# Kernel optimization log

Hardware: AMD Instinct MI355X
Metric: run time of the kernel (lower is better)

## Reference

```python
"""Two layers of a hybrid diffusion / flow-matching backbone over latent tokens with an un-noised context prefix.

Each layer: adaLN-modulated RMSNorm -> parallel head groups (bidirectional multi-scale retention |
bidirectional gated linear attention) that share one combined input projection and one output projection ->
gated residual; adaLN-modulated RMSNorm -> squared-ReLU MLP -> gated residual. Context tokens pass through the
same weights, are modulated by c_ctx, and read only context; each latent scan starts from the final context
state of the same direction.

Inputs:  x (BATCH, SEQ, D_MODEL), c (BATCH, D_MODEL), ctx (BATCH, CTX_LEN, D_MODEL), c_ctx (D_MODEL,),
         per-layer weights stacked on a leading DEPTH axis.
Output:  (BATCH, SEQ, D_MODEL) latent stream after the final RMSNorm.
"""
import jax
import jax.numpy as jnp
from jax import lax
import numpy as np

D_MODEL = 1024
BATCH = 8
SEQ = 4096
DEPTH = 2

GRID_W = 64
CTX_LEN = 256
N_RET_HEADS = 4
RET_HEAD_DIM = 128
N_GLA_HEADS = 4
GLA_KEY_DIM = 64
GLA_VAL_DIM = 128
GLA_GATE_RANK = 16
GLA_GATE_NORM = 16.0
D_FF = 4 * D_MODEL
CHUNK = 64
ROPE_BASE = 10000.0
LN2 = 0.6931471805599453
EPS = 1e-6

RET_W = N_RET_HEADS * RET_HEAD_DIM
GLA_K = N_GLA_HEADS * GLA_KEY_DIM
GLA_V = N_GLA_HEADS * GLA_VAL_DIM
MIX_W = RET_W + GLA_V
IN_SPLITS = (RET_W, RET_W, RET_W, RET_W, GLA_K, GLA_K, GLA_V, GLA_V, GLA_GATE_RANK, GLA_GATE_RANK)
IN_W = 4 * RET_W + 2 * GLA_K + 2 * GLA_V + 2 * GLA_GATE_RANK


def rmsnorm(x, g):
    xf = x.astype(jnp.float32)
    y = xf * lax.rsqrt(jnp.mean(xf * xf, axis=-1, keepdims=True) + EPS)
    return (y * g.astype(jnp.float32)).astype(x.dtype)


def head_layernorm(o):
    of = o.astype(jnp.float32)
    mu = jnp.mean(of, axis=-1, keepdims=True)
    var = jnp.mean(jnp.square(of - mu), axis=-1, keepdims=True)
    return ((of - mu) * lax.rsqrt(var + EPS)).astype(o.dtype)


def modulate(h, shift, scale):
    return h * (1.0 + scale) + shift


def to_heads(t, n_heads):
    b, l, _ = t.shape
    return t.reshape(b, l, n_heads, -1).transpose(0, 2, 1, 3)


def from_heads(t):
    b, h, l, d = t.shape
    return t.transpose(0, 2, 1, 3).reshape(b, l, h * d)


def grid_positions(n_rows):
    row = jnp.repeat(jnp.arange(n_rows), GRID_W).astype(jnp.float32)
    col = jnp.tile(jnp.arange(GRID_W), n_rows).astype(jnp.float32)
    return row, col


def rotary_2d(t, row_pos, col_pos):
    d = t.shape[-1]
    half = d // 2
    nf = half // 2
    inv = ROPE_BASE ** (-jnp.arange(nf, dtype=jnp.float32) / nf)

    def rot(u, p):
        ang = p[:, None] * inv[None, :]
        cos, sin = jnp.cos(ang), jnp.sin(ang)
        u1, u2 = u[..., :nf], u[..., nf:]
        return jnp.concatenate([u1 * cos - u2 * sin, u1 * sin + u2 * cos], axis=-1)

    tf = t.astype(jnp.float32)
    out = jnp.concatenate([rot(tf[..., :half], row_pos), rot(tf[..., half:], col_pos)], axis=-1)
    return out.astype(t.dtype)


def chunked_gated_linear_attention(q, k, v, log_a, s0, strict):
    """Chunkwise-recurrent gated linear attention.
    State: S_t = diag(a_t) S_{t-1} + k_t^T v_t.
    inclusive: o_t = q_t S_t ; strict: o_t = (q_t * a_t) S_{t-1}.
    q, k (B,H,L,dk); v (B,H,L,dv); log_a (B,H,L,dg) with dg in {1, dk}; s0 (B,H,dk,dv).
    """
    b_, h_, l_, _ = q.shape
    dv = v.shape[-1]
    n_chunks = l_ // CHUNK
    f32 = jnp.float32

    def blocks(t):
        return t.astype(f32).reshape(b_, h_, n_chunks, CHUNK, t.shape[-1]).transpose(2, 0, 1, 3, 4)

    qs, ks, vs, gs = blocks(q), blocks(k), blocks(v), blocks(log_a)
    mask = jnp.tril(jnp.ones((CHUNK, CHUNK), dtype=bool), -1 if strict else 0)

    def step(s, blk):
        qc, kc, vc, gc = blk
        cum = jnp.cumsum(gc, axis=-2)
        cum_last = cum[..., -1:, :]
        q_dec = qc * jnp.exp(cum)
        k_inv = kc * jnp.exp(-cum)
        k_end = kc * jnp.exp(cum_last - cum)
        scores = jnp.where(mask, jnp.einsum('bhtd,bhsd->bhts', q_dec, k_inv), 0.0)
        o = jnp.einsum('bhts,bhsv->bhtv', scores, vc) + jnp.einsum('bhtd,bhdv->bhtv', q_dec, s)
        s_new = jnp.exp(cum_last[..., 0, :])[..., :, None] * s + jnp.einsum('bhsd,bhsv->bhdv', k_end, vc)
        return s_new, o

    s_fin, o = lax.scan(step, s0.astype(f32), (qs, ks, vs, gs))
    o = o.transpose(1, 2, 0, 3, 4).reshape(b_, h_, l_, dv)
    return o.astype(v.dtype), s_fin


def bidirectional_scan(lat_in, ctx_in):
    """Forward (inclusive) + backward (strict) scans; context scans start from zero state and read only
    context; each latent scan starts from the final context state of its own direction."""
    q, k, v, a_f, a_b = lat_in
    cq, ck, cv, ca_f, ca_b = ctx_in
    b_, h_, _, dk = q.shape
    dv = v.shape[-1]
    zero = jnp.zeros((b_, h_, dk, dv), jnp.float32)

    def flip(t):
        return jnp.flip(t, axis=2)

    c_f, s_f = chunked_gated_linear_attention(cq, ck, cv, ca_f, zero, False)
    x_f, _ = chunked_gated_linear_attention(q, k, v, a_f, s_f, False)
    c_b, s_b = chunked_gated_linear_attention(flip(cq), flip(ck), flip(cv), flip(ca_b), zero, True)
    x_b, _ = chunked_gated_linear_attention(flip(q), flip(k), flip(v), flip(a_b), s_b, True)
    return x_f + flip(x_b), c_f + flip(c_b)


def project_in(h, w_in):
    offsets = np.cumsum(np.array(IN_SPLITS))[:-1].tolist()
    return jnp.split(h @ w_in, offsets, axis=-1)


def gla_log_gate(d, up, ub):
    return jax.nn.log_sigmoid((d @ up + ub).astype(jnp.float32)) / GLA_GATE_NORM


def hybrid_mixer(h, hc, w_in, ret_decay, gate_up, gate_b, gla_norm_g, row_pos, col_pos, need_ctx):
    lat = project_in(h, w_in)
    cx = project_in(hc, w_in)
    log_gamma = jnp.log1p(-jnp.exp(ret_decay.astype(jnp.float32)))

    def retention_inputs(parts, rotate):
        q = to_heads(parts[0], N_RET_HEADS) * (RET_HEAD_DIM ** -0.5)
        k = to_heads(parts[1], N_RET_HEADS)
        if rotate:
            q = rotary_2d(q, row_pos, col_pos)
            k = rotary_2d(k, row_pos, col_pos)
        v = to_heads(parts[2], N_RET_HEADS)
        shape = q.shape[:3] + (1,)
        a_f = jnp.broadcast_to(log_gamma[0][None, :, None, None], shape)
        a_b = jnp.broadcast_to(log_gamma[1][None, :, None, None], shape)
        return q, k, v, a_f, a_b

    def gla_inputs(parts):
        q = to_heads(parts[4], N_GLA_HEADS) * (GLA_KEY_DIM ** -0.5)
        k = to_heads(parts[5], N_GLA_HEADS)
        v = to_heads(parts[6], N_GLA_HEADS)
        a_f = to_heads(gla_log_gate(parts[8], gate_up[0], gate_b[0]), N_GLA_HEADS)
        a_b = to_heads(gla_log_gate(parts[9], gate_up[1], gate_b[1]), N_GLA_HEADS)
        return q, k, v, a_f, a_b

    r_lat, r_ctx = bidirectional_scan(retention_inputs(lat, True), retention_inputs(cx, False))
    g_lat, g_ctx = bidirectional_scan(gla_inputs(lat), gla_inputs(cx))

    def merge(r, g, parts):
        ret = from_heads(head_layernorm(r)) * jax.nn.silu(parts[3])
        gla = from_heads(rmsnorm(g, gla_norm_g)) * jax.nn.silu(parts[7])
        return jnp.concatenate([ret, gla], axis=-1)

    y_lat = merge(r_lat, g_lat, lat)
    y_ctx = merge(r_ctx, g_ctx, cx) if need_ctx else None
    return y_lat, y_ctx


def squared_relu_mlp(h, w1, w2):
    return jnp.square(jax.nn.relu(h @ w1)) @ w2


def setup_inputs(seed: int = 0) -> dict:
    key = jax.random.key(seed)
    ks = jax.random.split(key, 17)
    f32 = jnp.float32

    def nrm(k, shape, s):
        return jax.random.normal(k, shape, f32) * s

    heads = jnp.arange(N_RET_HEADS, dtype=f32)
    base = jnp.stack([-(5.0 + heads) * LN2, -(5.5 + heads) * LN2], axis=0)
    ret_decay = base[None] + nrm(ks[8], (DEPTH, 2, N_RET_HEADS), 0.01)
    return {
        'x': nrm(ks[0], (BATCH, SEQ, D_MODEL), 1.0),
        'c': nrm(ks[1], (BATCH, D_MODEL), 1.0),
        'ctx': nrm(ks[2], (BATCH, CTX_LEN, D_MODEL), 1.0),
        'c_ctx': nrm(ks[3], (D_MODEL,), 1.0),
        'ada_w': nrm(ks[4], (DEPTH, D_MODEL, 6 * D_MODEL), 0.5 * D_MODEL ** -0.5),
        'ada_b': nrm(ks[5], (DEPTH, 6 * D_MODEL), 0.02),
        'norm1_g': 1.0 + nrm(ks[6], (DEPTH, D_MODEL), 0.02),
        'w_in': nrm(ks[7], (DEPTH, D_MODEL, IN_W), D_MODEL ** -0.5),
        'ret_decay': ret_decay,
        'gla_gate_up': nrm(ks[9], (DEPTH, 2, GLA_GATE_RANK, GLA_K), GLA_GATE_RANK ** -0.5),
        'gla_gate_b': nrm(ks[10], (DEPTH, 2, GLA_K), 0.1),
        'gla_norm_g': 1.0 + nrm(ks[11], (DEPTH, GLA_VAL_DIM), 0.02),
        'w_out': nrm(ks[12], (DEPTH, MIX_W, D_MODEL), MIX_W ** -0.5),
        'norm2_g': 1.0 + nrm(ks[13], (DEPTH, D_MODEL), 0.02),
        'w_mlp1': nrm(ks[14], (DEPTH, D_MODEL, D_FF), D_MODEL ** -0.5),
        'w_mlp2': nrm(ks[15], (DEPTH, D_FF, D_MODEL), D_FF ** -0.5),
        'final_g': 1.0 + nrm(ks[16], (D_MODEL,), 0.02),
    }


def reference(x, c, ctx, c_ctx, ada_w, ada_b, norm1_g, w_in, ret_decay, gla_gate_up, gla_gate_b,
              gla_norm_g, w_out, norm2_g, w_mlp1, w_mlp2, final_g):
    n_rows = x.shape[1] // GRID_W
    row_pos, col_pos = grid_positions(n_rows)
    silu_c = jax.nn.silu(c)
    silu_cc = jax.nn.silu(c_ctx)
    for layer in range(DEPTH):
        need_ctx = layer < DEPTH - 1
        mod_x = silu_c @ ada_w[layer] + ada_b[layer]
        mod_c = silu_cc @ ada_w[layer] + ada_b[layer]
        sh1, sc1, g1, sh2, sc2, g2 = [m[:, None, :] for m in jnp.split(mod_x, 6, axis=-1)]
        csh1, csc1, cg1, csh2, csc2, cg2 = jnp.split(mod_c, 6, axis=-1)

        hx = modulate(rmsnorm(x, norm1_g[layer]), sh1, sc1)
        hc = modulate(rmsnorm(ctx, norm1_g[layer]), csh1, csc1)
        mx, mc = hybrid_mixer(hx, hc, w_in[layer], ret_decay[layer], gla_gate_up[layer], gla_gate_b[layer],
                              gla_norm_g[layer], row_pos, col_pos, need_ctx)
        x = x + g1 * (mx @ w_out[layer])
        hx = modulate(rmsnorm(x, norm2_g[layer]), sh2, sc2)
        x = x + g2 * squared_relu_mlp(hx, w_mlp1[layer], w_mlp2[layer])

        if need_ctx:
            ctx = ctx + cg1 * (mc @ w_out[layer])
            hc = modulate(rmsnorm(ctx, norm2_g[layer]), csh2, csc2)
            ctx = ctx + cg2 * squared_relu_mlp(hc, w_mlp1[layer], w_mlp2[layer])
    return rmsnorm(x, final_g)
```

## Files before the change

### kernel.hip

```cpp
#include <hip/hip_runtime.h>
#include <hip/hip_cooperative_groups.h>
#include <cstdio>
namespace cg = cooperative_groups;

#ifndef MULTI
#define MULTI 0
#endif

#define LAS __attribute__((address_space(3)))
typedef unsigned short bf16_t;
typedef short bf16x8 __attribute__((ext_vector_type(8)));
typedef float f32x4 __attribute__((ext_vector_type(4)));
typedef unsigned u32x2 __attribute__((ext_vector_type(2)));
typedef unsigned u32x4 __attribute__((ext_vector_type(4)));

constexpr int DM = 1024, NB = 8, SEQ = 4096, CTXL = 256, NLAT = NB * SEQ, NCTX = NB * CTXL, MTOT = NLAT + NCTX;
constexpr int INW = 3616, INWP = 3840, DFF = 4096;
constexpr int NPHASE = 18;
constexpr int LDS_BYTES = 131072;

constexpr size_t WS_WIN = 0;
constexpr size_t WS_WOUT = WS_WIN + (size_t)2 * INWP * DM * 2;
constexpr size_t WS_W1 = WS_WOUT + (size_t)2 * DM * DM * 2;
constexpr size_t WS_W2 = WS_W1 + (size_t)2 * DFF * DM * 2;
constexpr size_t WS_MOD = WS_W2 + (size_t)2 * DM * DFF * 2;
constexpr size_t WS_TAB = WS_MOD + (size_t)2 * 9 * 6 * DM * 4;
constexpr size_t WS_XCTX = WS_TAB + (size_t)2 * 2048 * 4;
constexpr size_t WS_H = WS_XCTX + (size_t)NCTX * DM * 4;
constexpr size_t WS_P = WS_H + (size_t)MTOT * DM * 2;
constexpr size_t WS_OB = WS_P + (size_t)MTOT * INW * 2;
constexpr size_t WS_END = WS_OB + (size_t)MTOT * DM * 2;
static_assert((size_t)MTOT * DFF * 2 <= WS_END - WS_P, "hmlp alias");
static_assert(WS_END <= (size_t)536870912, "ws");

struct Params {
    const float* x; const float* c; const float* ctx; const float* c_ctx; const float* ada_w; const float* ada_b; const float* norm1_g;
    const float* w_in; const float* ret_decay; const float* gate_up; const float* gate_b; const float* gla_norm_g; const float* w_out;
    const float* norm2_g; const float* w_mlp1; const float* w_mlp2; const float* final_g;
    float* out; unsigned char* ws; int ph_lo, ph_hi;
};

typedef float f32x2_t __attribute__((ext_vector_type(2)));
typedef __bf16 bf16x2_t __attribute__((ext_vector_type(2)));
__device__ __forceinline__ unsigned cvt_pk_bf16(float lo, float hi) { f32x2_t v = {lo, hi}; bf16x2_t b = __builtin_convertvector(v, bf16x2_t); return __builtin_bit_cast(unsigned, b); }
__device__ __forceinline__ bf16_t f2bf(float f) { return (bf16_t)(cvt_pk_bf16(f, 0.f) & 0xffffu); }
__device__ __forceinline__ float bf2f(short b) { return __uint_as_float(((unsigned)(unsigned short)b) << 16); }
__device__ __forceinline__ int otid() { int t = threadIdx.x; asm volatile("" : "+v"(t)); return t; }
__device__ __forceinline__ float silu_f(float v) { return v / (1.f + __expf(-v)); }

namespace pg8 {
constexpr int BM = 256, BK = 64, HALF = 128, HTB = HALF * BK * 2, STAGE_BYTES = 8 * HTB, NXCD = 8, WGM = 8;
__host__ __device__ __forceinline__ int lds_byte(int r, int c) { const int st = (r >> 4) * 2 + (c >> 5), rr = r & 15, cc = c & 31, ob = rr * 64 + cc * 2; return st * 1024 + (ob ^ (((ob >> 9) & 1) << 5)); }
__host__ __device__ __forceinline__ void stage_rc(int b, int& R, int& C) { const int st = b / 1024, sb = b % 1024, swz = sb ^ (((sb >> 9) & 1) << 5); R = (st >> 1) * 16 + swz / 64; C = (st & 1) * 32 + (swz % 64) / 2; }
__host__ __device__ __forceinline__ int perm32(int rho) { const int n = rho >> 4, i = rho & 15; return 8 * (i >> 2) + 4 * n + (i & 3); }
struct Unit { int pm, pn; };
struct Gemm { const bf16_t* A; const bf16_t* Bt; int M, N, K; };
struct StaticOrder {
    int nM, nN, nwg, G, c;
    __host__ __device__ void init(int M, int N, int G_, int c_) { nM = M / BM; nN = N / BM; nwg = nM * nN; G = G_; c = c_; }
    __host__ __device__ bool next(int i, Unit& u) const {
        const long L = (long)i * G + c; if (L >= nwg) return false;
        int wgid = (int)L; { const int q = nwg / NXCD, r = nwg % NXCD, xcd = wgid % NXCD, off = wgid / NXCD; wgid = (xcd < r ? xcd * (q + 1) : r * (q + 1) + (xcd - r) * q) + off; }
        const int nig = WGM * nN, gid = wgid / nig, fm = gid * WGM, gsz = (nM - fm) < WGM ? (nM - fm) : WGM;
        u.pm = fm + ((wgid % nig) % gsz); u.pn = (wgid % nig) / gsz; return true;
    }
    __device__ __forceinline__ void a_ready(const Unit&) const {}
    __device__ __forceinline__ void done(const Unit&) const {}
};

template <class Epi, class Sched>
__device__ __forceinline__ void gemm_phase(LAS unsigned char* lds, const Gemm g, const Sched& S, const Epi& E) {
    const int tid = otid(), wid = __builtin_amdgcn_readfirstlane(tid >> 6), lane = tid & 63, wr = wid >> 2, wc = wid & 3, fr = lane & 15, fq = lane >> 4;
    const int K = g.K, nt = K / BK;
    unsigned voffA[2], voffB[2];
#pragma unroll
    for (int i = 0; i < 2; ++i) { int R, C; stage_rc(tid * 16 + i * 8192, R, C); const int Rb = Epi::PERM ? ((R & ~31) + perm32(R & 31)) : R;
        voffA[i] = (unsigned)(R * K + C) * 2u; voffB[i] = (unsigned)(Rb * K + C) * 2u; }
    const size_t kstep = (size_t)(BK * 2);
    const size_t hstep = (size_t)HALF * K * 2;
    const size_t tstep = 2 * hstep;
    const unsigned ldsw = (unsigned)wid * 1024u;
    const int aoff = lds_byte(wr * 64 + fr, fq * 8), boff = lds_byte(wc * 32 + fr, fq * 8);
#define PG8_SA(b, h) (((b) * 2 + (h)) * HTB)
#define PG8_SB(b, h) ((4 + (b) * 2 + (h)) * HTB)
#define PG8_STAGE(bufoff, gbase, voff) do { _Pragma("unroll") for (int _i = 0; _i < 2; ++_i) \
        __builtin_amdgcn_global_load_lds((const unsigned*)((const char*)(gbase) + (voff)[_i]), (LAS unsigned*)(lds + (bufoff) + ldsw + _i * 8192), 16, 0, 0); } while (0)
#define PG8_LDA(dst, b, h) do { _Pragma("unroll") for (int m = 0; m < 4; ++m) _Pragma("unroll") for (int k = 0; k < 2; ++k) dst[m][k] = *(const LAS bf16x8*)(lds + PG8_SA(b, h) + aoff + m * 2048 + k * 1024); } while (0)
#define PG8_LDB(dst, b, h) do { _Pragma("unroll") for (int n = 0; n < 2; ++n) _Pragma("unroll") for (int k = 0; k < 2; ++k) dst[n][k] = *(const LAS bf16x8*)(lds + PG8_SB(b, h) + boff + n * 2048 + k * 1024); } while (0)
#define PG8_MMA(ai, bj, At, Bt) do { __builtin_amdgcn_s_setprio(1); _Pragma("unroll") for (int m = 0; m < 4; ++m) _Pragma("unroll") for (int n = 0; n < 2; ++n) _Pragma("unroll") for (int k = 0; k < 2; ++k) \
        acc[ai][bj][m][n] = __builtin_amdgcn_mfma_f32_16x16x32_bf16(Bt[n][k], At[m][k], acc[ai][bj][m][n], 0, 0, 0); __builtin_amdgcn_s_setprio(0); } while (0)
#define PG8_WAIT_V(n) asm volatile("s_waitcnt vmcnt(" #n ")" ::: "memory")
#define PG8_WAIT_L(n) asm volatile("s_waitcnt lgkmcnt(" #n ")" ::: "memory")
#define PG8_BAR __builtin_amdgcn_s_barrier()
#define PG8_SCHED __builtin_amdgcn_sched_barrier(0)
    Unit cur, nxt; int ui = 0;
    if (!S.next(0, cur)) return;
    f32x4 acc[2][2][4][2];
#pragma unroll
    for (int a = 0; a < 2; ++a)
#pragma unroll
        for (int b = 0; b < 2; ++b)
#pragma unroll
            for (int m = 0; m < 4; ++m)
#pragma unroll
                for (int n = 0; n < 2; ++n) acc[a][b][m][n] = (f32x4){0.f, 0.f, 0.f, 0.f};
    bf16x8 At[4][2], B0[2][2], B1[2][2];
    const char* cA = (const char*)g.A + (size_t)cur.pm * tstep; const char* cB = (const char*)g.Bt + (size_t)cur.pn * tstep;
    S.a_ready(cur);
    PG8_STAGE(PG8_SB(0, 0), cB, voffB); PG8_STAGE(PG8_SA(0, 0), cA, voffA); PG8_STAGE(PG8_SB(0, 1), cB + hstep, voffB); PG8_STAGE(PG8_SA(0, 1), cA + hstep, voffA);
    if (wr == 1) PG8_BAR;
    PG8_WAIT_V(4); PG8_BAR;
    PG8_STAGE(PG8_SB(1, 0), cB + kstep, voffB); PG8_STAGE(PG8_SA(1, 0), cA + kstep, voffA); PG8_STAGE(PG8_SB(1, 1), cB + hstep + kstep, voffB);
    PG8_WAIT_V(6); PG8_BAR;
    for (;;) {
        const bool has_next = S.next(ui + 1, nxt);
        const char* nA = has_next ? (const char*)g.A + (size_t)nxt.pm * tstep : cA; const char* nB = has_next ? (const char*)g.Bt + (size_t)nxt.pn * tstep : cB;
        for (int t = 0; t < nt; t += 2) {
            const bool last = (t == nt - 2);
            const char* a1 = cA + (size_t)(t + 1) * kstep;
            const char* a2 = last ? nA : cA + (size_t)(t + 2) * kstep; const char* b2 = last ? nB : cB + (size_t)(t + 2) * kstep;
            const char* a3 = a2 + kstep; const char* b3 = b2 + kstep;
            if (last && has_next) S.a_ready(nxt);
            PG8_LDB(B0, 0, 0); PG8_SCHED; PG8_LDA(At, 0, 0); PG8_STAGE(PG8_SA(1, 1), a1 + hstep, voffA);
            PG8_WAIT_L(8); PG8_BAR; PG8_WAIT_L(0); PG8_MMA(0, 0, At, B0); PG8_BAR; PG8_SCHED;
            PG8_LDB(B1, 0, 1); PG8_STAGE(PG8_SB(0, 0), b2, voffB);
            PG8_BAR; PG8_WAIT_L(0); PG8_MMA(0, 1, At, B1); PG8_BAR;
            PG8_LDA(At, 0, 1); PG8_STAGE(PG8_SA(0, 0), a2, voffA);
            PG8_BAR; PG8_WAIT_L(0); PG8_MMA(1, 0, At, B0); PG8_BAR; PG8_SCHED;
            PG8_STAGE(PG8_SB(0, 1), b2 + hstep, voffB);
            PG8_WAIT_V(6); PG8_BAR; PG8_MMA(1, 1, At, B1); PG8_BAR;
            PG8_LDB(B0, 1, 0); PG8_SCHED; PG8_LDA(At, 1, 0); PG8_STAGE(PG8_SA(0, 1), a2 + hstep, voffA);
            PG8_WAIT_L(8); PG8_BAR; PG8_WAIT_L(0); PG8_MMA(0, 0, At, B0); PG8_BAR; PG8_SCHED;
            PG8_LDB(B1, 1, 1); PG8_STAGE(PG8_SB(1, 0), b3, voffB);
            PG8_BAR; PG8_WAIT_L(0); PG8_MMA(0, 1, At, B1); PG8_BAR;
            PG8_LDA(At, 1, 1); PG8_STAGE(PG8_SA(1, 0), a3, voffA);
            PG8_BAR; PG8_WAIT_L(0); PG8_MMA(1, 0, At, B0); PG8_BAR; PG8_SCHED;
            PG8_STAGE(PG8_SB(1, 1), b3 + hstep, voffB);
            PG8_WAIT_V(6); PG8_BAR; PG8_MMA(1, 1, At, B1); PG8_BAR;
        }
        E(acc, cur, wr, wc, fr, fq);
        if (!has_next) break;
#pragma unroll
        for (int a = 0; a < 2; ++a)
#pragma unroll
            for (int b = 0; b < 2; ++b)
#pragma unroll
                for (int m = 0; m < 4; ++m)
#pragma unroll
                    for (int n = 0; n < 2; ++n) acc[a][b][m][n] = (f32x4){0.f, 0.f, 0.f, 0.f};
        cur = nxt; cA = nA; cB = nB; ++ui;
    }
    PG8_WAIT_V(0);
    if (wr == 0) PG8_BAR;
    PG8_BAR;
#undef PG8_SA
#undef PG8_SB
#undef PG8_STAGE
#undef PG8_LDA
#undef PG8_LDB
#undef PG8_MMA
#undef PG8_WAIT_V
#undef PG8_WAIT_L
#undef PG8_BAR
#undef PG8_SCHED
}
}

struct EpiP {
    static constexpr bool PERM = false;
    bf16_t* P;
    __device__ __forceinline__ void operator()(const f32x4 (&acc)[2][2][4][2], const pg8::Unit& u, int wr, int wc, int fr, int fq) const {
        const int row0 = u.pm * 256 + wr * 64 + fr, col0 = u.pn * 256 + wc * 32 + 4 * fq;
#pragma unroll
        for (int ai = 0; ai < 2; ++ai)
#pragma unroll
            for (int m = 0; m < 4; ++m) { bf16_t* rowp = P + (size_t)(row0 + ai * 128 + m * 16) * INW;
#pragma unroll
                for (int bj = 0; bj < 2; ++bj)
#pragma unroll
                    for (int n = 0; n < 2; ++n) { const int c = col0 + bj * 128 + n * 16; const f32x4 v = acc[ai][bj][m][n];
                        if (c < INW) { u32x2 w2; w2.x = cvt_pk_bf16(v[0], v[1]); w2.y = cvt_pk_bf16(v[2], v[3]); *(u32x2*)(rowp + c) = w2; } } }
    }
};
struct EpiRelu2 {
    static constexpr bool PERM = false;
    bf16_t* O;
    __device__ __forceinline__ void operator()(const f32x4 (&acc)[2][2][4][2], const pg8::Unit& u, int wr, int wc, int fr, int fq) const {
        const int row0 = u.pm * 256 + wr * 64 + fr, col0 = u.pn * 256 + wc * 32 + 4 * fq;
#pragma unroll
        for (int ai = 0; ai < 2; ++ai)
#pragma unroll
            for (int m = 0; m < 4; ++m) { bf16_t* rowp = O + (size_t)(row0 + ai * 128 + m * 16) * DFF;
#pragma unroll
                for (int bj = 0; bj < 2; ++bj)
#pragma unroll
                    for (int n = 0; n < 2; ++n) { const int c = col0 + bj * 128 + n * 16; f32x4 v = acc[ai][bj][m][n];
#pragma unroll
                        for (int j = 0; j < 4; ++j) { const float r = fmaxf(v[j], 0.f); v[j] = r * r; }
                        u32x2 w2; w2.x = cvt_pk_bf16(v[0], v[1]); w2.y = cvt_pk_bf16(v[2], v[3]); *(u32x2*)(rowp + c) = w2; } }
    }
};
struct EpiRes {
    static constexpr bool PERM = false;
    const float* xin_lat; const float* xin_ctx; float* xout_lat; float* xout_ctx; const float* gate;
    __device__ __forceinline__ void operator()(const f32x4 (&acc)[2][2][4][2], const pg8::Unit& u, int wr, int wc, int fr, int fq) const {
        const int row0 = u.pm * 256 + wr * 64 + fr, col0 = u.pn * 256 + wc * 32 + 4 * fq;
        const int rb = u.pm * 256;
        const bool isctx = rb >= NLAT;
        const int bidx = isctx ? 8 : (rb >> 12);
        const float* xi = isctx ? xin_ctx - (size_t)NLAT * DM : xin_lat;
        float* xo = isctx ? xout_ctx - (size_t)NLAT * DM : xout_lat;
        const float* gp = gate + (size_t)bidx * 6 * DM;
        f32x4 gv[2][2];
#pragma unroll
        for (int bj = 0; bj < 2; ++bj)
#pragma unroll
            for (int n = 0; n < 2; ++n) gv[bj][n] = *(const f32x4*)(gp + col0 + bj * 128 + n * 16);
#pragma unroll
        for (int ai = 0; ai < 2; ++ai)
#pragma unroll
            for (int m = 0; m < 4; ++m) { const size_t ro = (size_t)(row0 + ai * 128 + m * 16) * DM;
#pragma unroll
                for (int bj = 0; bj < 2; ++bj)
#pragma unroll
                    for (int n = 0; n < 2; ++n) { const int c = col0 + bj * 128 + n * 16; const f32x4 xv = *(const f32x4*)(xi + ro + c);
                        *(f32x4*)(xo + ro + c) = xv + gv[bj][n] * acc[ai][bj][m][n]; } }
    }
};

__device__ void transpose_tile(const float* __restrict__ src, int K, int N, bf16_t* __restrict__ dst, int tk, int tn, float* tile) {
    const int tid = otid(), k0 = tk * 64, n0 = tn * 64, cl = tid & 63, r0 = tid >> 6;
#pragma unroll
    for (int i = 0; i < 8; ++i) { const int r = r0 + 8 * i, n = n0 + cl; tile[r * 65 + cl] = (n < N) ? src[(size_t)(k0 + r) * N + n] : 0.f; }
    __syncthreads();
#pragma unroll
    for (int i = 0; i < 8; ++i) { const int rn = r0 + 8 * i; dst[(size_t)(n0 + rn) * K + k0 + cl] = f2bf(tile[cl * 65 + rn]); }
    __syncthreads();
}
__device__ void phase_prep(const Params& p, unsigned char* lds) {
    float* tile = (float*)lds;
    const int tid = otid();
    constexpr int T_IN = 16 * 60, T_OUT = 16 * 16, T_1 = 16 * 64, T_2 = 64 * 16, T_L = T_IN + T_OUT + T_1 + T_2;
    for (int t = blockIdx.x; t < 2 * T_L; t += gridDim.x) {
        const int l = t / T_L; int r = t % T_L;
        if (r < T_IN) transpose_tile(p.w_in + (size_t)l * DM * INW, DM, INW, (bf16_t*)(p.ws + WS_WIN) + (size_t)l * INWP * DM, r / 60, r % 60, tile);
        else if ((r -= T_IN) < T_OUT) transpose_tile(p.w_out + (size_t)l * DM * DM, DM, DM, (bf16_t*)(p.ws + WS_WOUT) + (size_t)l * DM * DM, r / 16, r % 16, tile);
        else if ((r -= T_OUT) < T_1) transpose_tile(p.w_mlp1 + (size_t)l * DM * DFF, DM, DFF, (bf16_t*)(p.ws + WS_W1) + (size_t)l * DFF * DM, r / 64, r % 64, tile);
        else { r -= T_1; transpose_tile(p.w_mlp2 + (size_t)l * DFF * DM, DFF, DM, (bf16_t*)(p.ws + WS_W2) + (size_t)l * DM * DFF, r / 16, r % 16, tile); }
    }
    float* red = (float*)lds;
    const int w = tid >> 6, lane = tid & 63;
    for (int it = blockIdx.x; it < 2 * 96; it += gridDim.x) {
        const int l = it / 96, j0 = (it % 96) * 64;
        float a[9];
#pragma unroll
        for (int r = 0; r < 9; ++r) a[r] = 0.f;
        const float* wp = p.ada_w + (size_t)l * DM * 6 * DM + j0 + lane;
        for (int k = w * 128; k < w * 128 + 128; ++k) {
            const float wv = wp[(size_t)k * 6 * DM];
#pragma unroll
            for (int r = 0; r < 9; ++r) { const float cv = (r < 8) ? p.c[r * DM + k] : p.c_ctx[k]; a[r] += silu_f(cv) * wv; }
        }
        __syncthreads();
#pragma unroll
        for (int r = 0; r < 9; ++r) red[(w * 9 + r) * 64 + lane] = a[r];
        __syncthreads();
        for (int idx = tid; idx < 9 * 64; idx += 512) { const int r = idx >> 6, ln = idx & 63; float s = 0.f;
#pragma unroll
            for (int ww = 0; ww < 8; ++ww) s += red[(ww * 9 + r) * 64 + ln];
            ((float*)(p.ws + WS_MOD))[((size_t)l * 9 + r) * 6 * DM + j0 + ln] = s + p.ada_b[(size_t)l * 6 * DM + j0 + ln]; }
    }
    if (blockIdx.x == gridDim.x - 1) {
        float* tab = (float*)(p.ws + WS_TAB);
        for (int idx = tid; idx < 2048; idx += 512) { const int pos = idx >> 5, i = idx & 31; const float inv = powf(10000.0f, -(float)i / 32.0f); const float ang = (float)pos * inv;
            tab[idx] = cosf(ang); tab[2048 + idx] = sinf(ang); }
    }
    __syncthreads();
}

__device__ __forceinline__ const float* xrow(const float* lat, const float* ctx, int m) { return m < NLAT ? lat + (size_t)m * DM : ctx + (size_t)(m - NLAT) * DM; }
__device__ void phase_norm(const Params& p, const float* xl, const float* xc, const float* g, const float* mod_l, int sh_off, int nrows) {
    const int tid_ = otid(); const int lane = tid_ & 63, gw = blockIdx.x * 8 + (tid_ >> 6), nw = gridDim.x * 8;
    bf16_t* H = (bf16_t*)(p.ws + WS_H);
    for (int m = gw; m < nrows; m += nw) {
        const float* xr = xrow(xl, xc, m);
        const int b = m < NLAT ? (m >> 12) : 8;
        const float* sh = mod_l + (size_t)b * 6 * DM + sh_off; const float* sc = sh + DM;
        f32x4 v[4]; float ss = 0.f;
#pragma unroll
        for (int i = 0; i < 4; ++i) { v[i] = *(const f32x4*)(xr + 4 * lane + 256 * i); ss += v[i][0] * v[i][0] + v[i][1] * v[i][1] + v[i][2] * v[i][2] + v[i][3] * v[i][3]; }
#pragma unroll
        for (int o = 32; o >= 1; o >>= 1) ss += __shfl_xor(ss, o);
        const float rinv = rsqrtf(ss * (1.0f / DM) + 1e-6f);
#pragma unroll
        for (int i = 0; i < 4; ++i) { const int c = 4 * lane + 256 * i; const f32x4 gg = *(const f32x4*)(g + c), s1 = *(const f32x4*)(sc + c), s0 = *(const f32x4*)(sh + c);
            f32x4 y;
#pragma unroll
            for (int j = 0; j < 4; ++j) y[j] = (v[i][j] * rinv * gg[j]) * (1.f + s1[j]) + s0[j];
            u32x2 w2; w2.x = cvt_pk_bf16(y[0], y[1]); w2.y = cvt_pk_bf16(y[2], y[3]); *(u32x2*)(H + (size_t)m * DM + c) = w2; }
    }
}
__device__ void phase_final(const Params& p) {
    const int tid_ = otid(); const int lane = tid_ & 63, gw = blockIdx.x * 8 + (tid_ >> 6), nw = gridDim.x * 8;
    for (int m = gw; m < NLAT; m += nw) {
        float* xr = p.out + (size_t)m * DM;
        f32x4 v[4]; float ss = 0.f;
#pragma unroll
        for (int i = 0; i < 4; ++i) { v[i] = *(const f32x4*)(xr + 4 * lane + 256 * i); ss += v[i][0] * v[i][0] + v[i][1] * v[i][1] + v[i][2] * v[i][2] + v[i][3] * v[i][3]; }
#pragma unroll
        for (int o = 32; o >= 1; o >>= 1) ss += __shfl_xor(ss, o);
        const float rinv = rsqrtf(ss * (1.0f / DM) + 1e-6f);
#pragma unroll
        for (int i = 0; i < 4; ++i) { const int c = 4 * lane + 256 * i; const f32x4 gg = *(const f32x4*)(p.final_g + c);
            f32x4 y;
#pragma unroll
            for (int j = 0; j < 4; ++j) y[j] = v[i][j] * rinv * gg[j];
            *(f32x4*)(xr + c) = y; }
    }
}

__device__ void phase_merge(const Params& p, int l, int nrows) {
    const int tid_ = otid(); const int lane = tid_ & 63, gw = blockIdx.x * 8 + (tid_ >> 6), nw = gridDim.x * 8;
    bf16_t* H = (bf16_t*)(p.ws + WS_H); const bf16_t* OB = (const bf16_t*)(p.ws + WS_OB); const bf16_t* P = (const bf16_t*)(p.ws + WS_P);
    const bool isgla = lane >= 32;
    const int gcol = isgla ? (2560 + 16 * lane) : (1536 + 16 * lane);
    const float* gn = p.gla_norm_g + l * 128 + ((16 * lane) & 127);
    for (int m = gw; m < nrows; m += nw) {
        const bf16x8 f0 = *(const bf16x8*)(H + (size_t)m * DM + 16 * lane), f1 = *(const bf16x8*)(H + (size_t)m * DM + 16 * lane + 8);
#ifdef NO_SCAN
        const bf16x8 b0 = (bf16x8){0,0,0,0,0,0,0,0}, b1 = b0; (void)OB;
#else
        const bf16x8 b0 = *(const bf16x8*)(OB + (size_t)m * DM + 16 * lane), b1 = *(const bf16x8*)(OB + (size_t)m * DM + 16 * lane + 8);
#endif
        const bf16x8 g0 = *(const bf16x8*)(P + (size_t)m * INW + gcol), g1 = *(const bf16x8*)(P + (size_t)m * INW + gcol + 8);
        float r[16]; float s1 = 0.f, s2 = 0.f;
#pragma unroll
        for (int j = 0; j < 8; ++j) { r[j] = bf2f(f0[j]) + bf2f(b0[j]); r[8 + j] = bf2f(f1[j]) + bf2f(b1[j]); }
#ifdef SANITIZE
#pragma unroll
        for (int j = 0; j < 16; ++j) { if (!(fabsf(r[j]) < 1e30f)) r[j] = 0.f; }
#endif
#ifdef SKIP_GLA
        if (isgla) {
#pragma unroll
            for (int j = 0; j < 16; ++j) r[j] = 0.f; }
#endif
#ifdef SKIP_RET
        if (!isgla) {
#pragma unroll
            for (int j = 0; j < 16; ++j) r[j] = 0.f; }
#endif
#pragma unroll
        for (int j = 0; j < 16; ++j) { s1 += r[j]; s2 += r[j] * r[j]; }
#pragma unroll
        for (int o = 1; o <= 4; o <<= 1) { s1 += __shfl_xor(s1, o); s2 += __shfl_xor(s2, o); }
        float y[16];
        if (!isgla) {
            const float mu = s1 * (1.f / 128.f); float sv = 0.f;
#pragma unroll
            for (int j = 0; j < 16; ++j) { const float d = r[j] - mu; sv += d * d; }
#pragma unroll
            for (int o = 1; o <= 4; o <<= 1) sv += __shfl_xor(sv, o);
            const float rs = rsqrtf(sv * (1.f / 128.f) + 1e-6f);
#pragma unroll
            for (int j = 0; j < 16; ++j) y[j] = (r[j] - mu) * rs;
        } else {
            float sv = 0.f;
#pragma unroll
            for (int o = 1; o <= 4; o <<= 1) sv += __shfl_xor(sv, o);
            const float rs = rsqrtf(s2 * (1.f / 128.f) + 1e-6f);
#pragma unroll
            for (int j = 0; j < 16; ++j) y[j] = r[j] * rs * gn[j] + 0.f * sv;
        }
        u32x4 o0, o1;
#pragma unroll
        for (int j = 0; j < 8; ++j) { y[j] *= silu_f(bf2f(g0[j])); y[8 + j] *= silu_f(bf2f(g1[j])); }
        o0.x = cvt_pk_bf16(y[0], y[1]); o0.y = cvt_pk_bf16(y[2], y[3]); o0.z = cvt_pk_bf16(y[4], y[5]); o0.w = cvt_pk_bf16(y[6], y[7]);
        o1.x = cvt_pk_bf16(y[8], y[9]); o1.y = cvt_pk_bf16(y[10], y[11]); o1.z = cvt_pk_bf16(y[12], y[13]); o1.w = cvt_pk_bf16(y[14], y[15]);
        *(u32x4*)(H + (size_t)m * DM + 16 * lane) = o0; *(u32x4*)(H + (size_t)m * DM + 16 * lane + 8) = o1;
    }
}

template <int DK, bool GLA>
__device__ __forceinline__ void scan_item(const Params& p, int l, unsigned char* lds, int b, int h, int dir, int dvs) {
    constexpr int QS = DK + 8, TS = 72, NT = DK / 32, NKS = DK / 32;
    bf16_t* QD = (bf16_t*)lds;
    bf16_t* KI = QD + 64 * QS;
    bf16_t* ST = KI + 64 * QS;
    bf16_t* KET = ST + 64 * QS;
    bf16_t* VT = KET + DK * TS;
    bf16_t* SC = VT + 64 * TS;
    float* DVEC = (float*)(SC + 64 * TS);
    float* CL = DVEC + DK;
    float* CUM = CL + DK;
    float* UP = CUM + 64 * 68;
    const int tid = otid(), lane = tid & 63, w = tid >> 6, fr = lane & 15, fq = lane >> 4;
    const bf16_t* P = (const bf16_t*)(p.ws + WS_P);
    bf16_t* O = (bf16_t*)(p.ws + (dir ? WS_OB : WS_H));
    const float* TABC = (const float*)(p.ws + WS_TAB); const float* TABS = TABC + 2048;
    const int ocol = (GLA ? 512 : 0) + 128 * h + 64 * dvs;
    const int qcol = GLA ? 2048 + 64 * h : 128 * h, kcol = GLA ? 2304 + 64 * h : 512 + 128 * h, vcol = (GLA ? 2560 : 1024) + 128 * h + 64 * dvs;
    float g = 0.f;
    if (!GLA) g = log1pf(-__expf(p.ret_decay[l * 8 + dir * 4 + h]));
    const int dkt = (DK == 128) ? w : (w >> 1);
    const int dvt0 = (DK == 128) ? 0 : 2 * (w & 1);
    f32x4 S[NT];
#pragma unroll
    for (int i = 0; i < NT; ++i) S[i] = (f32x4){0.f, 0.f, 0.f, 0.f};
    __syncthreads();
    for (int i = tid; i < 64 * QS / 2; i += 512) ((unsigned*)ST)[i] = 0u;
    if (GLA) {
        for (int i = tid; i < 16 * 64; i += 512) UP[i] = p.gate_up[((size_t)(l * 2 + dir) * 16 + (i >> 6)) * 256 + 64 * h + (i & 63)];
        if (tid < 64) UP[1024 + tid] = p.gate_b[(l * 2 + dir) * 256 + 64 * h + tid];
    } else {
        if (tid < DK) DVEC[tid] = __expf(64.f * g);
    }
    __syncthreads();
    const int s_a = tid >> 3, pr = tid & 7, c8a = (pr & 3) + 8 * (pr >> 2), c8g = tid & 7;
    bf16x8 nq1, nq2, nk1, nk2, nv1, nd0, nd1; f32x4 nc0, nc1, ns0, ns1;
    nq2 = nq1 = nk1 = nk2 = nv1 = nd0 = nd1 = (bf16x8){0, 0, 0, 0, 0, 0, 0, 0}; nc0 = nc1 = ns0 = ns1 = (f32x4){0.f, 0.f, 0.f, 0.f};
#define SCAN_STEP_GEOM(stp, isctx_, chunk_, m0_) \
    const bool isctx_ = (stp) < 4; \
    const int chunk_ = dir == 0 ? (isctx_ ? (stp) : (stp) - 4) : (isctx_ ? 3 - (stp) : 67 - (stp)); \
    const int m0_ = isctx_ ? (NLAT + b * CTXL + chunk_ * 64) : (b * SEQ + chunk_ * 64);
#define SCAN_ISSUE(stp) do { SCAN_STEP_GEOM(stp, ic_, ch_, mm_) \
        const bf16_t* rp_ = P + (size_t)(mm_ + s_a) * INW; \
        if (GLA) { const bf16_t* dp_ = P + (size_t)(mm_ + lane) * INW + 3584 + 16 * dir; nd0 = *(const bf16x8*)dp_; nd1 = *(const bf16x8*)(dp_ + 8); \
            nq1 = *(const bf16x8*)(rp_ + qcol + 8 * c8g); nk1 = *(const bf16x8*)(rp_ + kcol + 8 * c8g); } \
        else { nq1 = *(const bf16x8*)(rp_ + qcol + 8 * c8a); nq2 = *(const bf16x8*)(rp_ + qcol + 8 * (c8a + 4)); \
            nk1 = *(const bf16x8*)(rp_ + kcol + 8 * c8a); nk2 = *(const bf16x8*)(rp_ + kcol + 8 * (c8a + 4)); \
            const int pos_ = ic_ ? 0 : ((pr >> 2) ? s_a : ch_); \
            nc0 = *(const f32x4*)(TABC + pos_ * 32 + 8 * (pr & 3)); nc1 = *(const f32x4*)(TABC + pos_ * 32 + 8 * (pr & 3) + 4); \
            ns0 = *(const f32x4*)(TABS + pos_ * 32 + 8 * (pr & 3)); ns1 = *(const f32x4*)(TABS + pos_ * 32 + 8 * (pr & 3) + 4); } \
        nv1 = *(const bf16x8*)(rp_ + vcol + 8 * c8g); } while (0)
#define TSW(row, sgrp) ((row) * TS + (((((sgrp)) ^ ((row) >> 4)) & 7) << 3))
    SCAN_ISSUE(0);
    for (int step = 0; step < 68; ++step) {
        SCAN_STEP_GEOM(step, isctx, chunk, m0)
        const bf16x8 q1 = nq1, q2 = nq2, k1 = nk1, k2 = nk2, v1 = nv1, d0 = nd0, d1 = nd1; const f32x4 tc0 = nc0, tc1 = nc1, ts0 = ns0, ts1 = ns1;
        { const int nstep = step + 1 < 68 ? step + 1 : 67; SCAN_ISSUE(nstep); }
        (void)chunk;
        if (GLA) {
            float df[16];
#pragma unroll
            for (int r = 0; r < 8; ++r) { df[r] = bf2f(d0[r]); df[8 + r] = bf2f(d1[r]); }
#pragma unroll
            for (int c = 0; c < 8; ++c) {
                const int ch = 8 * w + c;
                float z = UP[1024 + ch];
#pragma unroll
                for (int r = 0; r < 16; ++r) z += df[r] * UP[r * 64 + ch];
                float v = (fminf(z, 0.f) - __logf(1.f + __expf(-fabsf(z)))) * (1.0f / 16.0f);
                if (dir == 0) {
#pragma unroll
                    for (int o = 1; o < 64; o <<= 1) { const float t = __shfl_up(v, o); if (lane >= o) v += t; }
                } else {
#pragma unroll
                    for (int o = 1; o < 64; o <<= 1) { const float t = __shfl_down(v, o); if (lane + o < 64) v += t; }
                }
                CUM[lane * 68 + ch] = v;
                const float tot = __shfl(v, dir == 0 ? 63 : 0);
                if (lane == 0) { CL[ch] = tot; DVEC[ch] = __expf(tot); }
            }
            __syncthreads();
        }
        {
            const int s = s_a;
            if (!GLA) {
                const float cum = dir == 0 ? g * (float)(s + 1) : g * (float)(64 - s), cl = 64.f * g;
                const float eq = __expf(cum) * 0.08838834764831845f, eki = __expf(-cum), eke = __expf(cl - cum);
                float cs[8], sn[8];
#pragma unroll
                for (int j = 0; j < 4; ++j) { cs[j] = isctx ? 1.f : tc0[j]; cs[4 + j] = isctx ? 1.f : tc1[j]; sn[j] = isctx ? 0.f : ts0[j]; sn[4 + j] = isctx ? 0.f : ts1[j]; }
                float qa[8], qb[8], ka[8], kb[8];
#pragma unroll
                for (int j = 0; j < 8; ++j) {
                    const float a1 = bf2f(q1[j]), a2 = bf2f(q2[j]), b1 = bf2f(k1[j]), b2 = bf2f(k2[j]);
                    qa[j] = a1 * cs[j] - a2 * sn[j]; qb[j] = a1 * sn[j] + a2 * cs[j];
                    ka[j] = b1 * cs[j] - b2 * sn[j]; kb[j] = b1 * sn[j] + b2 * cs[j];
                }
                u32x4 o;
                o.x = cvt_pk_bf16(qa[0] * eq, qa[1] * eq); o.y = cvt_pk_bf16(qa[2] * eq, qa[3] * eq); o.z = cvt_pk_bf16(qa[4] * eq, qa[5] * eq); o.w = cvt_pk_bf16(qa[6] * eq, qa[7] * eq);
                *(u32x4*)(QD + s * QS + 8 * c8a) = o;
                o.x = cvt_pk_bf16(qb[0] * eq, qb[1] * eq); o.y = cvt_pk_bf16(qb[2] * eq, qb[3] * eq); o.z = cvt_pk_bf16(qb[4] * eq, qb[5] * eq); o.w = cvt_pk_bf16(qb[6] * eq, qb[7] * eq);
                *(u32x4*)(QD + s * QS + 8 * (c8a + 4)) = o;
                o.x = cvt_pk_bf16(ka[0] * eki, ka[1] * eki); o.y = cvt_pk_bf16(ka[2] * eki, ka[3] * eki); o.z = cvt_pk_bf16(ka[4] * eki, ka[5] * eki); o.w = cvt_pk_bf16(ka[6] * eki, ka[7] * eki);
                *(u32x4*)(KI + s * QS + 8 * c8a) = o;
                o.x = cvt_pk_bf16(kb[0] * eki, kb[1] * eki); o.y = cvt_pk_bf16(kb[2] * eki, kb[3] * eki); o.z = cvt_pk_bf16(kb[4] * eki, kb[5] * eki); o.w = cvt_pk_bf16(kb[6] * eki, kb[7] * eki);
                *(u32x4*)(KI + s * QS + 8 * (c8a + 4)) = o;
#pragma unroll
                for (int j = 0; j < 8; ++j) { KET[TSW(8 * c8a + j, s >> 3) + (s & 7)] = f2bf(ka[j] * eke); KET[TSW(8 * (c8a + 4) + j, s >> 3) + (s & 7)] = f2bf(kb[j] * eke); }
            } else {
                const int c8 = c8g;
                const f32x4 cu0 = *(const f32x4*)(CUM + s * 68 + 8 * c8), cu1 = *(const f32x4*)(CUM + s * 68 + 8 * c8 + 4);
                const f32x4 cl0 = *(const f32x4*)(CL + 8 * c8), cl1 = *(const f32x4*)(CL + 8 * c8 + 4);
                float qd[8], ki[8];
#pragma unroll
                for (int j = 0; j < 8; ++j) {
                    const float cu = j < 4 ? cu0[j & 3] : cu1[j & 3], cl = j < 4 ? cl0[j & 3] : cl1[j & 3];
                    const float qv = bf2f(q1[j]), kv = bf2f(k1[j]);
                    qd[j] = qv * 0.125f * __expf(cu); ki[j] = kv * __expf(-cu);
                    KET[TSW(8 * c8 + j, s >> 3) + (s & 7)] = f2bf(kv * __expf(cl - cu));
                }
                u32x4 o;
                o.x = cvt_pk_bf16(qd[0], qd[1]); o.y = cvt_pk_bf16(qd[2], qd[3]); o.z = cvt_pk_bf16(qd[4], qd[5]); o.w = cvt_pk_bf16(qd[6], qd[7]);
                *(u32x4*)(QD + s * QS + 8 * c8) = o;
                o.x = cvt_pk_bf16(ki[0], ki[1]); o.y = cvt_pk_bf16(ki[2], ki[3]); o.z = cvt_pk_bf16(ki[4], ki[5]); o.w = cvt_pk_bf16(ki[6], ki[7]);
                *(u32x4*)(KI + s * QS + 8 * c8) = o;
            }
            {
                const int c8 = c8g;
#pragma unroll
                for (int j = 0; j < 8; ++j) VT[TSW(8 * c8 + j, s >> 3) + (s & 7)] = (bf16_t)v1[j];
            }
        }
        __syncthreads();
        {
            const int tt = w >> 1;
#pragma unroll
            for (int si = 0; si < 2; ++si) {
                const int st = 2 * (w & 1) + si;
                f32x4 acc = (f32x4){0.f, 0.f, 0.f, 0.f};
#pragma unroll
                for (int ks = 0; ks < NKS; ++ks) {
                    const bf16x8 a = *(const bf16x8*)(KI + (16 * st + fr) * QS + 32 * ks + 8 * fq);
                    const bf16x8 bb = *(const bf16x8*)(QD + (16 * tt + fr) * QS + 32 * ks + 8 * fq);
                    acc = __builtin_amdgcn_mfma_f32_16x16x32_bf16(a, bb, acc, 0, 0, 0);
                }
                const int t = 16 * tt + fr, s0 = 16 * st + 4 * fq;
                float v[4];
#pragma unroll
                for (int r = 0; r < 4; ++r) { const int s = s0 + r; const bool keep = dir == 0 ? (s <= t) : (s > t); v[r] = keep ? acc[r] : 0.f; }
                u32x2 w2; w2.x = cvt_pk_bf16(v[0], v[1]); w2.y = cvt_pk_bf16(v[2], v[3]);
                *(u32x2*)(SC + t * TS + s0) = w2;
            }
        }
        __syncthreads();
        {
            const int tt = w >> 1;
#pragma unroll
            for (int di = 0; di < 2; ++di) {
                const int dvt = 2 * (w & 1) + di;
                f32x4 acc = (f32x4){0.f, 0.f, 0.f, 0.f};
#pragma unroll
                for (int ks = 0; ks < 2; ++ks) {
                    const bf16x8 a = *(const bf16x8*)(VT + TSW(16 * dvt + fr, 4 * ks + fq));
                    const bf16x8 bb = *(const bf16x8*)(SC + (16 * tt + fr) * TS + 32 * ks + 8 * fq);
                    acc = __builtin_amdgcn_mfma_f32_16x16x32_bf16(a, bb, acc, 0, 0, 0);
                }
#pragma unroll
                for (int ks = 0; ks < NKS; ++ks) {
                    const bf16x8 a = *(const bf16x8*)(ST + (16 * dvt + fr) * QS + 32 * ks + 8 * fq);
                    const bf16x8 bb = *(const bf16x8*)(QD + (16 * tt + fr) * QS + 32 * ks + 8 * fq);
                    acc = __builtin_amdgcn_mfma_f32_16x16x32_bf16(a, bb, acc, 0, 0, 0);
                }
                u32x2 w2; w2.x = cvt_pk_bf16(acc[0], acc[1]); w2.y = cvt_pk_bf16(acc[2], acc[3]);
                *(u32x2*)(O + (size_t)(m0 + 16 * tt + fr) * DM + ocol + 16 * dvt + 4 * fq) = w2;
            }
            const f32x4 dv4 = *(const f32x4*)(DVEC + 16 * dkt + 4 * fq);
#pragma unroll
            for (int i = 0; i < NT; ++i) {
                const int dvt = dvt0 + i;
                S[i] = S[i] * dv4;
#pragma unroll
                for (int ks = 0; ks < 2; ++ks) {
                    const bf16x8 a = *(const bf16x8*)(KET + TSW(16 * dkt + fr, 4 * ks + fq));
                    const bf16x8 bb = *(const bf16x8*)(VT + TSW(16 * dvt + fr, 4 * ks + fq));
                    S[i] = __builtin_amdgcn_mfma_f32_16x16x32_bf16(a, bb, S[i], 0, 0, 0);
                }
            }
        }
        __syncthreads();
#pragma unroll
        for (int i = 0; i < NT; ++i) {
            const int dvt = dvt0 + i;
            u32x2 w2; w2.x = cvt_pk_bf16(S[i][0], S[i][1]); w2.y = cvt_pk_bf16(S[i][2], S[i][3]);
            *(u32x2*)(ST + (16 * dvt + fr) * QS + 16 * dkt + 4 * fq) = w2;
        }
    }
    __syncthreads();
#undef SCAN_STEP_GEOM
#undef SCAN_ISSUE
#undef TSW
}
__device__ void phase_scan(const Params& p, int l, unsigned char* lds) {
    for (int it = blockIdx.x; it < 256; it += gridDim.x) {
        const int isgla = it & 1, r = it >> 1;
        const int dvs = r & 1, dir = (r >> 1) & 1, h = (r >> 2) & 3, b = r >> 4;
#ifdef SKIP_GLA
        if (isgla) continue;
#endif
#ifdef SKIP_RET
        if (!isgla) continue;
#endif
        if (isgla) scan_item<64, true>(p, l, lds, b, h, dir, dvs);
        else scan_item<128, false>(p, l, lds, b, h, dir, dvs);
    }
}

__global__ void __launch_bounds__(512, 2) fwd_megakernel(Params p) {
    extern __shared__ __attribute__((aligned(16))) unsigned char shm[];
    cg::grid_group grid = cg::this_grid();
    const float* MOD = (const float*)(p.ws + WS_MOD);
    for (int ph = p.ph_lo; ph < p.ph_hi; ++ph) {
        if (ph == 0) phase_prep(p, shm);
        else if (ph == NPHASE - 1) phase_final(p);
        else {
            const int l = (ph - 1) >> 3, sub = (ph - 1) & 7;
            const float* mod_l = MOD + (size_t)l * 9 * 6 * DM;
            const float* xin_lat = l == 0 ? p.x : p.out; const float* xin_ctx = l == 0 ? p.ctx : (const float*)(p.ws + WS_XCTX);
            float* xo_lat = p.out; float* xo_ctx = (float*)(p.ws + WS_XCTX);
            const int mrows = l == 0 ? MTOT : NLAT;
            bf16_t* H = (bf16_t*)(p.ws + WS_H); bf16_t* Pm = (bf16_t*)(p.ws + WS_P);
            pg8::StaticOrder S;
            if (sub == 0) phase_norm(p, xin_lat, xin_ctx, p.norm1_g + l * DM, mod_l, 0, MTOT);
#ifndef NO_G1
            else if (sub == 1) { pg8::Gemm g{H, (const bf16_t*)(p.ws + WS_WIN) + (size_t)l * INWP * DM, MTOT, INWP, DM}; S.init(g.M, g.N, gridDim.x, blockIdx.x);
                EpiP E{Pm}; pg8::gemm_phase(( LAS unsigned char*)shm, g, S, E); }
#endif
#ifndef NO_SCAN
            else if (sub == 2) phase_scan(p, l, shm);
#endif
            else if (sub == 3) phase_merge(p, l, mrows);
#ifndef NO_G2
            else if (sub == 4) { pg8::Gemm g{H, (const bf16_t*)(p.ws + WS_WOUT) + (size_t)l * DM * DM, mrows, DM, DM}; S.init(g.M, g.N, gridDim.x, blockIdx.x);
                EpiRes E{xin_lat, xin_ctx, xo_lat, xo_ctx, mod_l + 2 * DM}; pg8::gemm_phase((LAS unsigned char*)shm, g, S, E); }
#endif
            else if (sub == 5) phase_norm(p, xo_lat, xo_ctx, p.norm2_g + l * DM, mod_l, 3 * DM, mrows);
#ifndef NO_G3
            else if (sub == 6) { pg8::Gemm g{H, (const bf16_t*)(p.ws + WS_W1) + (size_t)l * DFF * DM, mrows, DFF, DM}; S.init(g.M, g.N, gridDim.x, blockIdx.x);
                EpiRelu2 E{Pm}; pg8::gemm_phase((LAS unsigned char*)shm, g, S, E); }
#endif
#ifndef NO_G4
            else if (sub == 7) { pg8::Gemm g{Pm, (const bf16_t*)(p.ws + WS_W2) + (size_t)l * DM * DFF, mrows, DM, DFF}; S.init(g.M, g.N, gridDim.x, blockIdx.x);
                EpiRes E{xo_lat, xo_ctx, xo_lat, xo_ctx, mod_l + 5 * DM}; pg8::gemm_phase((LAS unsigned char*)shm, g, S, E); }
#endif
        }
        if (ph + 1 < p.ph_hi) grid.sync();
    }
}

extern "C" void kernel_launch(void* const* d_in, const int* in_sizes, int n_in, void* d_out, int out_size, void* d_ws, size_t ws_size, hipStream_t stream) {
    static int grid_blocks = 0;
    if (!grid_blocks) {
        int dev = 0, cus = 0, per_cu = 0;
        hipGetDevice(&dev);
        hipDeviceGetAttribute(&cus, hipDeviceAttributeMultiprocessorCount, dev);
        if (hipFuncSetAttribute((const void*)fwd_megakernel, hipFuncAttributeMaxDynamicSharedMemorySize, LDS_BYTES) != hipSuccess) fprintf(stderr, "hipFuncSetAttribute failed\n");
        if (hipOccupancyMaxActiveBlocksPerMultiprocessor(&per_cu, (const void*)fwd_megakernel, 512, LDS_BYTES) != hipSuccess || per_cu < 1) { fprintf(stderr, "occupancy query: %d\n", per_cu); per_cu = 1; }
        (void)hipGetLastError();
        grid_blocks = cus * per_cu;
        if (ws_size < WS_END) fprintf(stderr, "workspace too small: %zu < %zu\n", ws_size, (size_t)WS_END);
    }
    Params p{};
    p.x = (const float*)d_in[0]; p.c = (const float*)d_in[1]; p.ctx = (const float*)d_in[2]; p.c_ctx = (const float*)d_in[3]; p.ada_w = (const float*)d_in[4];
    p.ada_b = (const float*)d_in[5]; p.norm1_g = (const float*)d_in[6]; p.w_in = (const float*)d_in[7]; p.ret_decay = (const float*)d_in[8];
    p.gate_up = (const float*)d_in[9]; p.gate_b = (const float*)d_in[10]; p.gla_norm_g = (const float*)d_in[11]; p.w_out = (const float*)d_in[12];
    p.norm2_g = (const float*)d_in[13]; p.w_mlp1 = (const float*)d_in[14]; p.w_mlp2 = (const float*)d_in[15]; p.final_g = (const float*)d_in[16];
    p.out = (float*)d_out; p.ws = (unsigned char*)d_ws;
#if MULTI
    for (int ph = 0; ph < NPHASE; ++ph) {
        p.ph_lo = ph; p.ph_hi = ph + 1;
        hipLaunchKernelGGL(fwd_megakernel, dim3(grid_blocks), dim3(512), LDS_BYTES, stream, p);
    }
#else
    p.ph_lo = 0; p.ph_hi = NPHASE;
    void* args[] = {&p};
    hipError_t e = hipLaunchCooperativeKernel((const void*)fwd_megakernel, dim3(grid_blocks), dim3(512), args, LDS_BYTES, stream);
    if (e != hipSuccess) fprintf(stderr, "cooperative launch failed: %s (grid %d)\n", hipGetErrorString(e), grid_blocks);
#endif
}
```

Measured before the change: 3.954 ms.

## Compute GLA gate projection with MFMA and segmented prefix scan

Replaces the per-lane scalar 16-rank gate projection in the GLA scan with bf16 MFMA, using a hi/lo bf16 split of the fp32 gate weights to keep near-fp32 accuracy. The 64-step shuffle-based prefix sum over chunk positions becomes a 4-element in-register scan plus three cross-quadrant shuffles, and per-16-row partial totals are stored to LDS. The consumers then add these partials to rebuild the cumulative and chunk-total log-decays, and DVEC is computed from them. This is meant to cut VALU and shuffle work in the gate path, at the cost of more LDS reads and more complex indexing.

```diff
diff --git a/kernel.hip b/kernel.hip
--- a/kernel.hip
+++ b/kernel.hip
@@ -409,9 +409,21 @@
     for (int i = 0; i < NT; ++i) S[i] = (f32x4){0.f, 0.f, 0.f, 0.f};
     __syncthreads();
     for (int i = tid; i < 64 * QS / 2; i += 512) ((unsigned*)ST)[i] = 0u;
+    bf16x8 uph[2], upl[2]; float ubv[2];
+    uph[0] = uph[1] = upl[0] = upl[1] = (bf16x8){0, 0, 0, 0, 0, 0, 0, 0}; ubv[0] = ubv[1] = 0.f;
+    float* TT = UP;
     if (GLA) {
-        for (int i = tid; i < 16 * 64; i += 512) UP[i] = p.gate_up[((size_t)(l * 2 + dir) * 16 + (i >> 6)) * 256 + 64 * h + (i & 63)];
-        if (tid < 64) UP[1024 + tid] = p.gate_b[(l * 2 + dir) * 256 + 64 * h + tid];
+#pragma unroll
+        for (int ci = 0; ci < 2; ++ci) {
+            const int ch = 16 * (2 * (w & 1) + ci) + fr;
+#pragma unroll
+            for (int j = 0; j < 8; ++j) {
+                const float val = (fq < 2) ? p.gate_up[((size_t)(l * 2 + dir) * 16 + 8 * fq + j) * 256 + 64 * h + ch] : 0.f;
+                const bf16_t hi = f2bf(val); const float rem = val - bf2f((short)hi);
+                uph[ci][j] = (short)hi; upl[ci][j] = (short)f2bf(rem);
+            }
+            ubv[ci] = p.gate_b[(l * 2 + dir) * 256 + 64 * h + ch];
+        }
     } else {
         if (tid < DK) DVEC[tid] = __expf(64.f * g);
     }
@@ -425,7 +437,7 @@
     const int m0_ = isctx_ ? (NLAT + b * CTXL + chunk_ * 64) : (b * SEQ + chunk_ * 64);
 #define SCAN_ISSUE(stp) do { SCAN_STEP_GEOM(stp, ic_, ch_, mm_) \
         const bf16_t* rp_ = P + (size_t)(mm_ + s_a) * INW; \
-        if (GLA) { const bf16_t* dp_ = P + (size_t)(mm_ + lane) * INW + 3584 + 16 * dir; nd0 = *(const bf16x8*)dp_; nd1 = *(const bf16x8*)(dp_ + 8); \
+        if (GLA) { if (fq < 2) { const bf16_t* dp_ = P + (size_t)(mm_ + 16 * (w >> 1) + fr) * INW + 3584 + 16 * dir + 8 * fq; nd0 = *(const bf16x8*)dp_; } \
             nq1 = *(const bf16x8*)(rp_ + qcol + 8 * c8g); nk1 = *(const bf16x8*)(rp_ + kcol + 8 * c8g); } \
         else { nq1 = *(const bf16x8*)(rp_ + qcol + 8 * c8a); nq2 = *(const bf16x8*)(rp_ + qcol + 8 * (c8a + 4)); \
             nk1 = *(const bf16x8*)(rp_ + kcol + 8 * c8a); nk2 = *(const bf16x8*)(rp_ + kcol + 8 * (c8a + 4)); \
@@ -441,26 +453,29 @@
         { const int nstep = step + 1 < 68 ? step + 1 : 67; SCAN_ISSUE(nstep); }
         (void)chunk;
         if (GLA) {
-            float df[16];
-#pragma unroll
-            for (int r = 0; r < 8; ++r) { df[r] = bf2f(d0[r]); df[8 + r] = bf2f(d1[r]); }
-#pragma unroll
-            for (int c = 0; c < 8; ++c) {
-                const int ch = 8 * w + c;
-                float z = UP[1024 + ch];
-#pragma unroll
-                for (int r = 0; r < 16; ++r) z += df[r] * UP[r * 64 + ch];
-                float v = (fminf(z, 0.f) - __logf(1.f + __expf(-fabsf(z)))) * (1.0f / 16.0f);
+            const int st = w >> 1;
+#pragma unroll
+            for (int ci = 0; ci < 2; ++ci) {
+                const int ch = 16 * (2 * (w & 1) + ci) + fr;
+                f32x4 z = __builtin_amdgcn_mfma_f32_16x16x32_bf16(d0, uph[ci], (f32x4){0.f, 0.f, 0.f, 0.f}, 0, 0, 0);
+                z = __builtin_amdgcn_mfma_f32_16x16x32_bf16(d0, upl[ci], z, 0, 0, 0);
+                float la[4], pz[4];
+#pragma unroll
+                for (int r = 0; r < 4; ++r) { const float zz = z[r] + ubv[ci]; la[r] = (fminf(zz, 0.f) - __logf(1.f + __expf(-fabsf(zz)))) * (1.0f / 16.0f); }
+                float T, ex = 0.f;
                 if (dir == 0) {
-#pragma unroll
-                    for (int o = 1; o < 64; o <<= 1) { const float t = __shfl_up(v, o); if (lane >= o) v += t; }
+                    pz[0] = la[0]; pz[1] = pz[0] + la[1]; pz[2] = pz[1] + la[2]; pz[3] = pz[2] + la[3]; T = pz[3];
+                    const float t1 = __shfl_up(T, 16), t2 = __shfl_up(T, 32), t3 = __shfl_up(T, 48);
+                    if (fq >= 1) ex += t1; if (fq >= 2) ex += t2; if (fq >= 3) ex += t3;
                 } else {
-#pragma unroll
-                    for (int o = 1; o < 64; o <<= 1) { const float t = __shfl_down(v, o); if (lane + o < 64) v += t; }
-                }
-                CUM[lane * 68 + ch] = v;
-                const float tot = __shfl(v, dir == 0 ? 63 : 0);
-                if (lane == 0) { CL[ch] = tot; DVEC[ch] = __expf(tot); }
+                    pz[3] = la[3]; pz[2] = pz[3] + la[2]; pz[1] = pz[2] + la[1]; pz[0] = pz[1] + la[0]; T = pz[0];
+                    const float t1 = __shfl_down(T, 16), t2 = __shfl_down(T, 32), t3 = __shfl_down(T, 48);
+                    if (fq <= 2) ex += t1; if (fq <= 1) ex += t2; if (fq == 0) ex += t3;
+                }
+                const float ttot = __shfl(T + ex, dir == 0 ? 48 + fr : fr);
+#pragma unroll
+                for (int r = 0; r < 4; ++r) CUM[(16 * st + 4 * fq + r) * 68 + ch] = pz[r] + ex;
+                if (fq == 0) TT[st * 64 + ch] = ttot;
             }
             __syncthreads();
         }
@@ -492,8 +507,19 @@
                 for (int j = 0; j < 8; ++j) { KET[TSW(8 * c8a + j, s >> 3) + (s & 7)] = f2bf(ka[j] * eke); KET[TSW(8 * (c8a + 4) + j, s >> 3) + (s & 7)] = f2bf(kb[j] * eke); }
             } else {
                 const int c8 = c8g;
-                const f32x4 cu0 = *(const f32x4*)(CUM + s * 68 + 8 * c8), cu1 = *(const f32x4*)(CUM + s * 68 + 8 * c8 + 4);
-                const f32x4 cl0 = *(const f32x4*)(CL + 8 * c8), cl1 = *(const f32x4*)(CL + 8 * c8 + 4);
+                f32x4 cu0 = *(const f32x4*)(CUM + s * 68 + 8 * c8), cu1 = *(const f32x4*)(CUM + s * 68 + 8 * c8 + 4);
+                f32x4 cl0 = (f32x4){0.f, 0.f, 0.f, 0.f}, cl1 = cl0;
+#pragma unroll
+                for (int t4 = 0; t4 < 4; ++t4) {
+                    const f32x4 a0 = *(const f32x4*)(TT + t4 * 64 + 8 * c8), a1 = *(const f32x4*)(TT + t4 * 64 + 8 * c8 + 4);
+                    cl0 += a0; cl1 += a1;
+                    const bool inc = dir == 0 ? (t4 < (s >> 4)) : (t4 > (s >> 4));
+                    if (inc) { cu0 += a0; cu1 += a1; }
+                }
+                if (s == 0) {
+#pragma unroll
+                    for (int j = 0; j < 4; ++j) { DVEC[8 * c8 + j] = __expf(cl0[j]); DVEC[8 * c8 + 4 + j] = __expf(cl1[j]); }
+                }
                 float qd[8], ki[8];
 #pragma unroll
                 for (int j = 0; j < 8; ++j) {
```

After: 3.451 ms. -12.7%, faster.
